# Performance work log

Measured on AMD Instinct MI355X. Metric: run time of the kernel, lower is better.

Reference implementation:

```python
import jax, jax.numpy as jnp
from jax import lax

D_MODEL = 2048
BATCH = 2
SEQ = 8192
DEPTH = 4
DEC_BATCH = 16
DEC_SEQ = 64

CHUNK = 64
N_MIXERS = 2
N_RWKV_LAYERS = (DEPTH + 1) // 2
N_GLA_LAYERS = DEPTH // 2
RWKV_HEAD = 64
RWKV_HEADS = D_MODEL // RWKV_HEAD
RWKV_DECAY_LORA = 96
RWKV_AAA_LORA = 96
RWKV_MV_LORA = 64
RWKV_GATE_LORA = 256
RWKV_GN_EPS = 64e-5
GLA_HEADS = 4
GLA_DK = D_MODEL // 2
GLA_DV = D_MODEL
GLA_HEAD_K = GLA_DK // GLA_HEADS
GLA_HEAD_V = GLA_DV // GLA_HEADS
GLA_GATE_RANK = 16
GLA_GATE_NORMALIZER = 16.0
GLA_NORM_EPS = 1e-5
FFN_HIDDEN = 5632
CONV_WIDTH = 3
NORM_EPS = 1e-6


def rmsnorm(x, g):
    xf = x.astype(jnp.float32)
    y = xf * lax.rsqrt(jnp.mean(xf * xf, axis=-1, keepdims=True) + NORM_EPS)
    return y.astype(x.dtype) * g


def _wkv7_step(S, inp):
    r, d, k, v, kk, a = inp
    sa = jnp.einsum('bhvk,bhk->bhv', S, -kk)
    S = S * d[:, :, None, :] + sa[..., None] * (kk * a)[:, :, None, :] + v[..., None] * k[:, :, None, :]
    o = jnp.einsum('bhvk,bhk->bhv', S, r)
    return S, o


def rwkv7_time_mix(x, x_prev, wkv0, v_first, vres, mix, w0, w1, w2, a0, a1, a2,
                   g1, g2, k_k, k_a, r_k, wr, wk, wv, wo, lnx_w, lnx_b):
    B, T, D = x.shape
    H, N = RWKV_HEADS, RWKV_HEAD
    xx = jnp.concatenate([x_prev[:, None, :].astype(x.dtype), x[:, :-1, :]], axis=1) - x
    xr, xw, xk, xv, xa, xg = [x + xx * mix[m] for m in range(6)]
    r = xr @ wr
    w = -jax.nn.softplus(-(w0 + jnp.tanh(xw @ w1) @ w2)) - 0.5
    k = xk @ wk
    v = xv @ wv
    if vres is None:
        v_first = v
    else:
        v0, v1, v2 = vres
        v = v + (v_first - v) * jax.nn.sigmoid(v0 + (xv @ v1) @ v2)
    a = jax.nn.sigmoid(a0 + (xa @ a1) @ a2)
    g = jax.nn.sigmoid(xg @ g1) @ g2
    kk = (k * k_k).reshape(B, T, H, N).astype(jnp.float32)
    kk = kk / jnp.maximum(jnp.sqrt(jnp.sum(kk * kk, axis=-1, keepdims=True)), 1e-12)
    k = k * (1 + (a - 1) * k_a)
    heads = lambda t: t.reshape(B, T, H, N).astype(jnp.float32)
    rh, kh, vh, ah = heads(r), heads(k), heads(v), heads(a)
    dh = jnp.exp(-jnp.exp(heads(w)))
    tmaj = lambda t: jnp.moveaxis(t, 1, 0)
    S, o = lax.scan(_wkv7_step, wkv0.astype(jnp.float32),
                    (tmaj(rh), tmaj(dh), tmaj(kh), tmaj(vh), tmaj(kk), tmaj(ah)))
    o = jnp.moveaxis(o, 0, 1)
    mu = jnp.mean(o, axis=-1, keepdims=True)
    var = jnp.mean(jnp.square(o - mu), axis=-1, keepdims=True)
    o = ((o - mu) * lax.rsqrt(var + RWKV_GN_EPS)).reshape(B, T, D).astype(x.dtype) * lnx_w + lnx_b
    bonus = (jnp.sum(rh * kh * r_k, axis=-1, keepdims=True) * vh).reshape(B, T, D).astype(x.dtype)
    out = ((o + bonus) * g) @ wo
    return out, x[:, -1, :], S.astype(wkv0.dtype), v_first


def gla_chunked(q, k, v, g, S0):
    B, H, T, DK = q.shape
    C = min(CHUNK, T)
    n = T // C
    blk = lambda t: jnp.moveaxis(t.reshape(B, H, n, C, t.shape[-1]), 2, 0)
    causal = jnp.tril(jnp.ones((C, C), dtype=bool))

    def step(S, inp):
        qc, kc, vc, gc = inp
        cum = jnp.cumsum(gc, axis=-2)
        last = cum[:, :, -1:, :]
        qe = qc * jnp.exp(cum)
        ke = kc * jnp.exp(-cum)
        scores = jnp.where(causal, jnp.einsum('bhid,bhjd->bhij', qe, ke), 0.0)
        o = jnp.einsum('bhij,bhjv->bhiv', scores, vc) + jnp.einsum('bhid,bhdv->bhiv', qe, S)
        S = S * jnp.exp(last)[:, :, 0, :, None] + jnp.einsum('bhjd,bhjv->bhdv', kc * jnp.exp(last - cum), vc)
        return S, o

    S, o = lax.scan(step, S0, (blk(q), blk(k), blk(v), blk(g)))
    o = jnp.moveaxis(o, 0, 2).reshape(B, H, T, v.shape[-1])
    return o, S


def gla_time_mix(x, S0, w_in, gk_w2, gk_b, head_norm, wo):
    B, T, D = x.shape
    proj = x @ w_in
    q, k, v, gate, lr = jnp.split(
        proj, [GLA_DK, 2 * GLA_DK, 2 * GLA_DK + GLA_DV, 2 * GLA_DK + 2 * GLA_DV], axis=-1)
    gk = jax.nn.log_sigmoid((lr @ gk_w2 + gk_b).astype(jnp.float32)) / GLA_GATE_NORMALIZER
    hk = lambda t: t.reshape(B, T, GLA_HEADS, GLA_HEAD_K).transpose(0, 2, 1, 3).astype(jnp.float32)
    qh = hk(q) * GLA_HEAD_K ** -0.5
    kh, gh = hk(k), hk(gk)
    vh = v.reshape(B, T, GLA_HEADS, GLA_HEAD_V).transpose(0, 2, 1, 3).astype(jnp.float32)
    o, S = gla_chunked(qh, kh, vh, gh, S0.astype(jnp.float32))
    o = o * lax.rsqrt(jnp.mean(o * o, axis=-1, keepdims=True) + GLA_NORM_EPS)
    o = o.transpose(0, 2, 1, 3).astype(x.dtype) * head_norm
    o = o.reshape(B, T, GLA_DV) * jax.nn.silu(gate)
    return o @ wo, S.astype(S0.dtype)


def conv_ffn(x, conv_state, w_up, conv_w, conv_b, w_down):
    T = x.shape[1]
    u = x @ w_up
    up = jnp.concatenate([conv_state.astype(u.dtype), u], axis=1)
    c = conv_b + sum(conv_w[i] * up[:, i:i + T] for i in range(CONV_WIDTH))
    val, gate = jnp.split(c, 2, axis=-1)
    return (jax.nn.silu(gate) * val) @ w_down, up[:, T:]


def run_trunk(x, shift_st, wkv_st, gla_st, conv_st, prm):
    new_shift, new_wkv, new_gla, new_conv = [], [], [], []
    v_first = None
    for i in range(DEPTH):
        h = rmsnorm(x, prm['norm_mix'][i])
        j = i // N_MIXERS
        if i % N_MIXERS == 0:
            vres = None if j == 0 else (prm['rwkv_v0'][j - 1], prm['rwkv_v1'][j - 1], prm['rwkv_v2'][j - 1])
            out, s_shift, s_wkv, v_first = rwkv7_time_mix(
                h, shift_st[j], wkv_st[j], v_first, vres, prm['rwkv_mix'][j],
                prm['rwkv_w0'][j], prm['rwkv_w1'][j], prm['rwkv_w2'][j],
                prm['rwkv_a0'][j], prm['rwkv_a1'][j], prm['rwkv_a2'][j],
                prm['rwkv_g1'][j], prm['rwkv_g2'][j], prm['rwkv_k_k'][j], prm['rwkv_k_a'][j],
                prm['rwkv_r_k'][j], prm['rwkv_wr'][j], prm['rwkv_wk'][j], prm['rwkv_wv'][j],
                prm['rwkv_wo'][j], prm['rwkv_lnx_w'][j], prm['rwkv_lnx_b'][j])
            new_shift.append(s_shift)
            new_wkv.append(s_wkv)
        else:
            out, s_gla = gla_time_mix(h, gla_st[j], prm['gla_w_in'][j], prm['gla_gk_w2'][j],
                                      prm['gla_gk_b'][j], prm['gla_head_norm'][j], prm['gla_wo'][j])
            new_gla.append(s_gla)
        x = x + out
        h = rmsnorm(x, prm['norm_ffn'][i])
        out, s_conv = conv_ffn(h, conv_st[i], prm['ffn_w_up'][i], prm['ffn_conv_w'][i],
                               prm['ffn_conv_b'][i], prm['ffn_w_down'][i])
        new_conv.append(s_conv)
        x = x + out
    y = rmsnorm(x, prm['norm_final'])
    return y, jnp.stack(new_shift), jnp.stack(new_wkv), jnp.stack(new_gla), jnp.stack(new_conv)


def setup_inputs(seed: int = 0) -> dict:
    key = jax.random.key(seed)
    ks = jax.random.split(key, 40)
    f32 = jnp.float32
    nrm = lambda k, shape, s: jax.random.normal(k, shape, f32) * s
    LA, LB, D, H, N, F2 = N_RWKV_LAYERS, N_GLA_LAYERS, D_MODEL, RWKV_HEADS, RWKV_HEAD, 2 * FFN_HIDDEN
    w_in_cols = 2 * GLA_DK + 2 * GLA_DV + GLA_GATE_RANK
    conv_shift = jnp.zeros((CONV_WIDTH, F2), f32).at[CONV_WIDTH - 1].set(1.0)
    return {
        'x_prompt': nrm(ks[0], (BATCH, SEQ, D), 1.0),
        'x_sample': nrm(ks[1], (DEC_BATCH, DEC_SEQ, D), 1.0),
        'state_rwkv_shift': nrm(ks[2], (LA, DEC_BATCH, D), 1.0),
        'state_rwkv_wkv': nrm(ks[3], (LA, DEC_BATCH, H, N, N), 0.2),
        'state_gla': nrm(ks[4], (LB, DEC_BATCH, GLA_HEADS, GLA_HEAD_K, GLA_HEAD_V), 0.1),
        'state_ffn_conv': nrm(ks[5], (DEPTH, DEC_BATCH, CONV_WIDTH - 1, F2), 1.0),
        'norm_mix': 1.0 + nrm(ks[6], (DEPTH, D), 0.02),
        'norm_ffn': 1.0 + nrm(ks[7], (DEPTH, D), 0.02),
        'norm_final': 1.0 + nrm(ks[8], (D,), 0.02),
        'rwkv_mix': jax.random.uniform(ks[9], (LA, 6, D), f32),
        'rwkv_w0': jax.random.uniform(ks[10], (LA, D), f32, -6.0, -1.0),
        'rwkv_w1': nrm(ks[11], (LA, D, RWKV_DECAY_LORA), D ** -0.5),
        'rwkv_w2': nrm(ks[12], (LA, RWKV_DECAY_LORA, D), 0.1 * RWKV_DECAY_LORA ** -0.5),
        'rwkv_a0': nrm(ks[13], (LA, D), 0.1),
        'rwkv_a1': nrm(ks[14], (LA, D, RWKV_AAA_LORA), D ** -0.5),
        'rwkv_a2': nrm(ks[15], (LA, RWKV_AAA_LORA, D), 0.1 * RWKV_AAA_LORA ** -0.5),
        'rwkv_v0': nrm(ks[16], (LA - 1, D), 0.1),
        'rwkv_v1': nrm(ks[17], (LA - 1, D, RWKV_MV_LORA), D ** -0.5),
        'rwkv_v2': nrm(ks[18], (LA - 1, RWKV_MV_LORA, D), 0.1 * RWKV_MV_LORA ** -0.5),
        'rwkv_g1': nrm(ks[19], (LA, D, RWKV_GATE_LORA), D ** -0.5),
        'rwkv_g2': nrm(ks[20], (LA, RWKV_GATE_LORA, D), RWKV_GATE_LORA ** -0.5),
        'rwkv_k_k': 0.85 + nrm(ks[21], (LA, D), 0.05),
        'rwkv_k_a': 1.0 + nrm(ks[22], (LA, D), 0.05),
        'rwkv_r_k': nrm(ks[23], (LA, H, N), 0.1),
        'rwkv_wr': nrm(ks[24], (LA, D, D), D ** -0.5),
        'rwkv_wk': nrm(ks[25], (LA, D, D), D ** -0.5),
        'rwkv_wv': nrm(ks[26], (LA, D, D), D ** -0.5),
        'rwkv_wo': nrm(ks[27], (LA, D, D), 0.5 * D ** -0.5),
        'rwkv_lnx_w': 1.0 + nrm(ks[28], (LA, D), 0.02),
        'rwkv_lnx_b': nrm(ks[29], (LA, D), 0.01),
        'gla_w_in': nrm(ks[30], (LB, D, w_in_cols), D ** -0.5),
        'gla_gk_w2': nrm(ks[31], (LB, GLA_GATE_RANK, GLA_DK), GLA_GATE_RANK ** -0.5),
        'gla_gk_b': nrm(ks[32], (LB, GLA_DK), 0.1),
        'gla_head_norm': 1.0 + nrm(ks[33], (LB, GLA_HEAD_V), 0.02),
        'gla_wo': nrm(ks[34], (LB, GLA_DV, D), 0.5 * GLA_DV ** -0.5),
        'ffn_w_up': nrm(ks[35], (DEPTH, D, F2), D ** -0.5),
        'ffn_conv_w': conv_shift + nrm(ks[36], (DEPTH, CONV_WIDTH, F2), 0.3),
        'ffn_conv_b': nrm(ks[37], (DEPTH, F2), 0.01),
        'ffn_w_down': nrm(ks[38], (DEPTH, FFN_HIDDEN, D), 0.5 * FFN_HIDDEN ** -0.5),
    }
# ... rest of the reference not shown
```

## Files before the change

### kernel.hip

```cpp
#include <hip/hip_runtime.h>
#include <hip/hip_cooperative_groups.h>
#include <cstdio>
#include <cstdint>
namespace cg = cooperative_groups;

#define LAS __attribute__((address_space(3)))
typedef unsigned short bf16_t;
typedef short bf16x8 __attribute__((ext_vector_type(8)));
typedef float f32x4 __attribute__((ext_vector_type(4)));
typedef float f32x16 __attribute__((ext_vector_type(16)));
typedef unsigned u32x4 __attribute__((ext_vector_type(4)));
typedef unsigned u32x2 __attribute__((ext_vector_type(2)));

constexpr int DM = 2048, MROWS = 17408, MPROMPT = 16384;
constexpr int FH = 5632, F2 = 11264;
constexpr int LDS_BYTES = 147456;
constexpr size_t MiB = 1u << 20;
constexpr size_t WS_WT = 1 * MiB;
constexpr size_t WS_A = 411 * MiB;
constexpr size_t WS_B = 819 * MiB;
constexpr size_t WS_VF = 1227 * MiB;
constexpr size_t WS_END = 1295 * MiB;
constexpr size_t ACT = (size_t)MROWS * DM;
constexpr size_t RW_SZ = (size_t)7168 * 2048 + (size_t)8192 * 256 + (size_t)2048 * 2048;
// ... 17 lines not shown
__device__ __forceinline__ float shx(float v, int lane, int o) { return __builtin_bit_cast(float, __builtin_amdgcn_ds_bpermute((lane ^ o) << 2, __builtin_bit_cast(int, v))); }
__device__ __forceinline__ float wave_sum(float v, int lane) {
#pragma unroll
    for (int o = 1; o < 64; o <<= 1) v += shx(v, lane, o);
    return v;
}
__device__ __forceinline__ float sum8(float v, int lane) { v += shx(v, lane, 1); v += shx(v, lane, 2); v += shx(v, lane, 4); return v; }
__device__ __forceinline__ int crow(int reg, int h) { return (reg & 3) + 8 * (reg >> 2) + 4 * h; }

namespace pg8 {
constexpr int BM = 256, BK = 64, HALF = 128, HTB = HALF * BK * 2, STAGE_BYTES = 8 * HTB, NXCD = 8, WGM = 8;
__host__ __device__ __forceinline__ int lds_byte(int r, int c) { const int st = (r >> 4) * 2 + (c >> 5), rr = r & 15, cc = c & 31, ob = rr * 64 + cc * 2; return st * 1024 + (ob ^ (((ob >> 9) & 1) << 5)); }
__host__ __device__ __forceinline__ void stage_rc(int b, int& R, int& C) { const int st = b / 1024, sb = b % 1024, swz = sb ^ (((sb >> 9) & 1) << 5); R = (st >> 1) * 16 + swz / 64; C = (st & 1) * 32 + (swz % 64) / 2; }
__host__ __device__ __forceinline__ int perm32(int rho) { const int n = rho >> 4, i = rho & 15; return 8 * (i >> 2) + 4 * n + (i & 3); }

struct Unit { int pm, pn; };
struct Gemm { const bf16_t* A; const bf16_t* Bt; int M, N, K; int mode; size_t astride; };
__device__ __forceinline__ const char* a_of(const Gemm& g, int pn) {
    int s = 0;
    if (g.mode == 1) s = pn < 8 ? 0 : pn < 16 ? 2 : pn < 24 ? 3 : pn == 24 ? 1 : pn == 25 ? 4 : pn == 26 ? 5 : 3;
    else if (g.mode == 2) s = pn >> 3;
    return (const char*)g.A + (size_t)s * g.astride;
}
struct StaticOrder {
    int nM, nN, nwg, G, c;
    __device__ void init(int M, int N, int G_, int c_) { nM = M / BM; nN = N / BM; nwg = nM * nN; G = G_; c = c_; }
    __device__ bool next(int i, Unit& u) const {
        const long L = (long)i * G + c; if (L >= nwg) return false;
        int wgid = (int)L; { const int q = nwg / NXCD, r = nwg % NXCD, xcd = wgid % NXCD, off = wgid / NXCD; wgid = (xcd < r ? xcd * (q + 1) : r * (q + 1) + (xcd - r) * q) + off; }
        const int nig = WGM * nN, gid = wgid / nig, fm = gid * WGM, gsz = (nM - fm) < WGM ? (nM - fm) : WGM;
        u.pm = fm + ((wgid % nig) % gsz); u.pn = (wgid % nig) / gsz; return true;
    }
};

template <class F> struct Epi {
    static constexpr bool PERM = true;
    F f;
    __device__ __forceinline__ void operator()(const f32x4 (&acc)[2][2][4][2], const Unit& u, int wr, int wc, int fr, int fq) const {
        { int t_ = threadIdx.x; asm volatile("" : "+v"(t_)); const int l_ = t_ & 63, w_ = __builtin_amdgcn_readfirstlane(t_ >> 6); fr = l_ & 15; fq = l_ >> 4; wr = w_ >> 2; wc = w_ & 3; }
        const int row0 = u.pm * BM + wr * 64 + fr, col0 = u.pn * BM + wc * 32 + 8 * fq;
#pragma unroll
        for (int ai = 0; ai < 2; ++ai)
#pragma unroll
            for (int m = 0; m < 4; ++m)
#pragma unroll
                for (int bj = 0; bj < 2; ++bj) f(row0 + ai * HALF + m * 16, col0 + bj * HALF, acc[ai][bj][m][0], acc[ai][bj][m][1]);
    }
};

template <class EpiT>
__device__ __forceinline__ void gemm_phase(LAS unsigned char* lds, const Gemm g, const StaticOrder& S, const EpiT& E) {
    int tid = threadIdx.x; asm volatile("" : "+v"(tid));
    const int wid = __builtin_amdgcn_readfirstlane(tid >> 6), lane = tid & 63, wr = wid >> 2, wc = wid & 3, fr = lane & 15, fq = lane >> 4;
    const int K = g.K, nt = K / BK;
    unsigned voffA[2], voffB[2];
#pragma unroll
    for (int i = 0; i < 2; ++i) { int R, C; stage_rc(tid * 16 + i * 8192, R, C); const int Rb = EpiT::PERM ? ((R & ~31) + perm32(R & 31)) : R;
        voffA[i] = (unsigned)(R * K + C) * 2u; voffB[i] = (unsigned)(Rb * K + C) * 2u; }
    const size_t kstep = (size_t)(BK * 2);
    const size_t hstep = (size_t)HALF * K * 2;
    const size_t tstep = 2 * hstep;
    const unsigned ldsw = (unsigned)wid * 1024u;
    const int aoff = lds_byte(wr * 64 + fr, fq * 8), boff = lds_byte(wc * 32 + fr, fq * 8);
#define PG8_SA(b, h) (((b) * 2 + (h)) * HTB)
#define PG8_SB(b, h) ((4 + (b) * 2 + (h)) * HTB)
#define PG8_STAGE(bufoff, gbase, voff) do { _Pragma("unroll") for (int _i = 0; _i < 2; ++_i) \
        __builtin_amdgcn_global_load_lds((const unsigned*)((const char*)(gbase) + (voff)[_i]), (LAS unsigned*)(lds + (bufoff) + ldsw + _i * 8192), 16, 0, 0); } while (0)
#define PG8_LDA(dst, b, h) do { _Pragma("unroll") for (int m = 0; m < 4; ++m) _Pragma("unroll") for (int k = 0; k < 2; ++k) dst[m][k] = *(const LAS bf16x8*)(lds + PG8_SA(b, h) + aoff + m * 2048 + k * 1024); } while (0)
#define PG8_LDB(dst, b, h) do { _Pragma("unroll") for (int n = 0; n < 2; ++n) _Pragma("unroll") for (int k = 0; k < 2; ++k) dst[n][k] = *(const LAS bf16x8*)(lds + PG8_SB(b, h) + boff + n * 2048 + k * 1024); } while (0)
// ... 3 lines not shown
#define PG8_WAIT_L(n) asm volatile("s_waitcnt lgkmcnt(" #n ")" ::: "memory")
#define PG8_BAR __builtin_amdgcn_s_barrier()
#define PG8_SCHED __builtin_amdgcn_sched_barrier(0)
    Unit cur, nxt; int ui = 0;
    if (!S.next(0, cur)) return;
    f32x4 acc[2][2][4][2];
#pragma unroll
    for (int a = 0; a < 2; ++a)
#pragma unroll
        for (int b = 0; b < 2; ++b)
#pragma unroll
            for (int m = 0; m < 4; ++m)
#pragma unroll
                for (int n = 0; n < 2; ++n) acc[a][b][m][n] = (f32x4){0.f, 0.f, 0.f, 0.f};
    bf16x8 At[4][2], B0[2][2], B1[2][2];
    const char* cA = a_of(g, cur.pn) + (size_t)cur.pm * tstep; const char* cB = (const char*)g.Bt + (size_t)cur.pn * tstep;
    PG8_STAGE(PG8_SB(0, 0), cB, voffB); PG8_STAGE(PG8_SB(0, 1), cB + hstep, voffB); PG8_STAGE(PG8_SA(0, 0), cA, voffA); PG8_STAGE(PG8_SA(0, 1), cA + hstep, voffA);
    if (wr == 1) PG8_BAR;
    PG8_WAIT_V(2); PG8_BAR;
    PG8_STAGE(PG8_SB(1, 0), cB + kstep, voffB); PG8_STAGE(PG8_SA(1, 0), cA + kstep, voffA); PG8_STAGE(PG8_SB(1, 1), cB + hstep + kstep, voffB);
    PG8_WAIT_V(6); PG8_BAR;
    for (;;) {
        const bool has_next = S.next(ui + 1, nxt);
        const char* nA = has_next ? a_of(g, nxt.pn) + (size_t)nxt.pm * tstep : cA; const char* nB = has_next ? (const char*)g.Bt + (size_t)nxt.pn * tstep : cB;
        for (int t = 0; t < nt; t += 2) {
            const bool last = (t == nt - 2);
            const char* a1 = cA + (size_t)(t + 1) * kstep;
            const char* a2 = last ? nA : cA + (size_t)(t + 2) * kstep; const char* b2 = last ? nB : cB + (size_t)(t + 2) * kstep;
            const char* a3 = a2 + kstep; const char* b3 = b2 + kstep;
            PG8_LDB(B0, 0, 0); PG8_LDB(B1, 0, 1); PG8_SCHED; PG8_LDA(At, 0, 0); PG8_STAGE(PG8_SA(1, 1), a1 + hstep, voffA);
            PG8_WAIT_V(8); PG8_WAIT_L(0); PG8_BAR; PG8_MMA(0, 0, At, B0); PG8_MMA(0, 1, At, B1); PG8_BAR; PG8_SCHED;
            PG8_LDA(At, 0, 1); PG8_STAGE(PG8_SB(0, 0), b2, voffB); PG8_STAGE(PG8_SB(0, 1), b2 + hstep, voffB); PG8_STAGE(PG8_SA(0, 0), a2, voffA);
            PG8_WAIT_V(8); PG8_WAIT_L(0); PG8_BAR; PG8_MMA(1, 0, At, B0); PG8_MMA(1, 1, At, B1); PG8_BAR; PG8_SCHED;
            PG8_LDB(B0, 1, 0); PG8_LDB(B1, 1, 1); PG8_SCHED; PG8_LDA(At, 1, 0); PG8_STAGE(PG8_SA(0, 1), a2 + hstep, voffA);
            PG8_WAIT_V(8); PG8_WAIT_L(0); PG8_BAR; PG8_MMA(0, 0, At, B0); PG8_MMA(0, 1, At, B1); PG8_BAR; PG8_SCHED;
            PG8_LDA(At, 1, 1); PG8_STAGE(PG8_SB(1, 0), b3, voffB); PG8_STAGE(PG8_SB(1, 1), b3 + hstep, voffB); PG8_STAGE(PG8_SA(1, 0), a3, voffA);
            PG8_WAIT_V(8); PG8_WAIT_L(0); PG8_BAR; PG8_MMA(1, 0, At, B0); PG8_MMA(1, 1, At, B1); PG8_BAR; PG8_SCHED;
        }
        if (wr == 0) PG8_BAR;
// ... 17 lines not shown
#undef PG8_STAGE
#undef PG8_LDA
#undef PG8_LDB
#undef PG8_MMA
#undef PG8_WAIT_V
#undef PG8_WAIT_L
#undef PG8_BAR
#undef PG8_SCHED
}
}

__device__ __forceinline__ void store8bf(bf16_t* p, f32x4 a, f32x4 b) {
    u32x4 w; w.x = cvt_pk_bf16(a[0], a[1]); w.y = cvt_pk_bf16(a[2], a[3]); w.z = cvt_pk_bf16(b[0], b[1]); w.w = cvt_pk_bf16(b[2], b[3]);
    *(u32x4*)p = w;
}
struct FRes { float* X;
    __device__ __forceinline__ void operator()(int row, int col, f32x4 a, f32x4 b) const {
        float* p = X + (size_t)row * DM + col; f32x4 x0 = *(f32x4*)p, x1 = *(f32x4*)(p + 4); *(f32x4*)p = x0 + a; *(f32x4*)(p + 4) = x1 + b; } };
struct FR1 { bf16_t *R, *K, *V, *L;
    __device__ __forceinline__ void operator()(int row, int col, f32x4 a, f32x4 b) const {
        if (col < 6144) { const int g = col >> 11; const size_t o = (size_t)row * DM + (col & 2047); if (g == 0) store8bf(R + o, a, b); else if (g == 1) store8bf(K + o, a, b); else store8bf(V + o, a, b); }
        else { const int t = (col - 6144) >> 8, c = col & 255;
            if (t == 0) { for (int i = 0; i < 4; ++i) { a[i] = 1.f - 2.f / (1.f + __expf(2.f * a[i])); b[i] = 1.f - 2.f / (1.f + __expf(2.f * b[i])); } }
            else if (t == 2) { for (int i = 0; i < 4; ++i) { a[i] = sigmoidf_(a[i]); b[i] = sigmoidf_(b[i]); } }
            store8bf(L + (size_t)t * MROWS * 256 + (size_t)row * 256 + c, a, b); } } };
__device__ __forceinline__ float decay_of(float z) { return -0.60653065971f / (1.f + __expf(-z)); }
struct FR2 { float* DD; bf16_t *AA, *GG, *VG; const float *w0, *a0, *v0;
    __device__ __forceinline__ void operator()(int row, int col, f32x4 a, f32x4 b) const {
        const int g = col >> 11, c = col & 2047; const size_t off = (size_t)row * DM + c;
        if (g == 0) { f32x4 z0 = *(const f32x4*)(w0 + c), z1 = *(const f32x4*)(w0 + c + 4); a += z0; b += z1;
            for (int i = 0; i < 4; ++i) { a[i] = decay_of(a[i]); b[i] = decay_of(b[i]); }
            *(f32x4*)(DD + off) = a; *(f32x4*)(DD + off + 4) = b; }
        else if (g == 1) { f32x4 z0 = *(const f32x4*)(a0 + c), z1 = *(const f32x4*)(a0 + c + 4); a += z0; b += z1;
            for (int i = 0; i < 4; ++i) { a[i] = sigmoidf_(a[i]); b[i] = sigmoidf_(b[i]); } store8bf(AA + off, a, b); }
        else if (g == 2) { store8bf(GG + off, a, b); }
        else { f32x4 z0 = *(const f32x4*)(v0 + c), z1 = *(const f32x4*)(v0 + c + 4); a += z0; b += z1;
            for (int i = 0; i < 4; ++i) { a[i] = sigmoidf_(a[i]); b[i] = sigmoidf_(b[i]); } store8bf(VG + off, a, b); } } };
struct FG1 { bf16_t* PROJ; float* LR;
    __device__ __forceinline__ void operator()(int row, int col, f32x4 a, f32x4 b) const {
        if (col < 6144) { if (col < 1024) { a *= 0.0625f; b *= 0.0625f; } store8bf(PROJ + (size_t)row * 6144 + col, a, b); }
        else if (col < 6160) { float* p = LR + (size_t)row * 16 + (col - 6144); *(f32x4*)p = a; *(f32x4*)(p + 4) = b; } } };
struct FUp { bf16_t* U; float* pconv; float* sconv;
    __device__ __forceinline__ void operator()(int row, int col, f32x4 a, f32x4 b) const {
        store8bf(U + (size_t)row * F2 + col, a, b);
        if (row < MPROMPT) { const int t = row & 8191; if (t >= 8190) { float* p = pconv + ((size_t)((row >> 13) * 2 + (t - 8190))) * F2 + col; *(f32x4*)p = a; *(f32x4*)(p + 4) = b; } }
        else { const int rr = row - MPROMPT, t = rr & 63; if (t >= 62) { float* p = sconv + ((size_t)((rr >> 6) * 2 + (t - 62))) * F2 + col; *(f32x4*)p = a; *(f32x4*)(p + 4) = b; } } } };

__device__ __forceinline__ void tr_item(const float* W, int K, int N, bf16_t* WT, int Kpad, int Npad, float* scr, int item, int lane) {
    const int nblk = Npad / 32, kb = item / nblk, nb = item % nblk, k0 = 64 * kb, n0 = 32 * nb;
    const int n = n0 + (lane & 31);
#pragma unroll
    for (int i = 0; i < 32; ++i) { const int kk = 2 * i + (lane >> 5); const int k = k0 + kk; scr[kk * 33 + (lane & 31)] = (k < K && n < N) ? W[(size_t)k * N + n] : 0.f; }
    asm volatile("s_waitcnt lgkmcnt(0)" ::: "memory");
    const int c = lane & 7;
#pragma unroll
    for (int j = 0; j < 4; ++j) { const int nn = (lane >> 3) + 8 * j; const float* s = scr + (8 * c) * 33 + nn;
        u32x4 o; o.x = cvt_pk_bf16(s[0 * 33], s[1 * 33]); o.y = cvt_pk_bf16(s[2 * 33], s[3 * 33]); o.z = cvt_pk_bf16(s[4 * 33], s[5 * 33]); o.w = cvt_pk_bf16(s[6 * 33], s[7 * 33]);
        *(u32x4*)(WT + (size_t)(n0 + nn) * Kpad + k0 + 8 * c) = o; }
// ... 135 lines not shown
                        if (lastrow) *((f32x4*)shout + lane + 64 * q) = h;
#pragma unroll
                        for (int m = 0; m < 6; ++m) {
                            const f32x4 mx = *((const f32x4*)(mix + (size_t)m * DM) + lane + 64 * q);
                            const f32x4 o = h + dlt * mx;
                            u32x2 w; w.x = cvt_pk_bf16(o[0], o[1]); w.y = cvt_pk_bf16(o[2], o[3]);
                            *((u32x2*)(HB + (size_t)m * ACT + (size_t)row * DM) + lane + 64 * q) = w;
                        }
                    }
                }
            }
            fast_grid_barrier((unsigned*)ldp(tab, 40), tab);
            {
                BASES RWKV_PTRS
                pg8::Gemm g{HB, W1, MROWS, jl == 0 ? 6912 : 7168, 2048, 1, ACT * 2};
                pg8::StaticOrder S; S.init(g.M, g.N, G, (int)blockIdx.x);
                pg8::Epi<FR1> E{FR1{Rb, Kb, Vb, Lb}};
                pg8::gemm_phase(ldsl, g, S, E);
            }
            fast_grid_barrier((unsigned*)ldp(tab, 40), tab);
            {
                BASES RWKV_PTRS
                pg8::Gemm g{Lb, W2, MROWS, jl == 0 ? 6144 : 8192, 256, 2, (size_t)MROWS * 256 * 2};
                pg8::StaticOrder S; S.init(g.M, g.N, G, (int)blockIdx.x);
                pg8::Epi<FR2> E{FR2{DD, AA, GG, VG, IN(10) + (size_t)jl * DM, IN(13) + (size_t)jl * DM, IN(16) + (size_t)(jl > 0 ? jl - 1 : 0) * DM}};
                pg8::gemm_phase(ldsl, g, S, E);
            }
            fast_grid_barrier((unsigned*)ldp(tab, 40), tab);
            {
                PHASE_IDS BASES RWKV_PTRS
                float* Obuf = (float*)(RA + 272 * MiB); float* RK = (float*)(RB + 204 * MiB); float* DTg = (float*)(RB + 208 * MiB);
                const float* k_k = IN(21) + (size_t)jl * DM; const float* k_a = IN(22) + (size_t)jl * DM; const float* r_k = IN(23) + (size_t)jl * DM;
                const int l32 = lane & 31, hl = lane >> 5;
#define S1_BAR do { asm volatile("s_waitcnt lgkmcnt(0)" ::: "memory"); __builtin_amdgcn_s_barrier(); asm volatile("" ::: "memory"); } while (0)
                const int st = tid >> 3, c0 = (tid & 7) * 8;
                u32x4 pr_, pk_, pv_, pa_, pvf_ = (u32x4){0u, 0u, 0u, 0u}, pvg_ = (u32x4){0u, 0u, 0u, 0u}; f32x4 pd0_, pd1_;
#define S1_FETCH(it) do { const size_t _off = (size_t)(((it) >> 5) * 64 + st) * DM + ((it) & 31) * 64 + c0; \
                    pr_ = *(const u32x4*)(Rb + _off); pk_ = *(const u32x4*)(Kb + _off); pv_ = *(const u32x4*)(Vb + _off); pa_ = *(const u32x4*)(AA + _off); \
                    pd0_ = *(const f32x4*)(DD + _off); pd1_ = *(const f32x4*)(DD + _off + 4); \
// ... 306 lines not shown
#pragma unroll
                            for (int i = 0; i < 8; ++i) v[i] = v[i] + (vf[i] - v[i]) * vg[i]; }
                        const float rk = RK[(size_t)(r0 + st) * 32 + h];
                        float y[8];
#pragma unroll
                        for (int i = 0; i < 8; ++i) y[i] = (o[i] * rstd * lnw[col + i] + lnb[col + i] + rk * v[i]) * g8[i];
                        *(u32x4*)(Y + off) = pack8(y);
                    }
                    __syncthreads();
                }
            }
            fast_grid_barrier((unsigned*)ldp(tab, 40), tab);
            {
                BASES RWKV_PTRS
                pg8::Gemm g{Y, WO, MROWS, 2048, 2048, 0, 0};
                pg8::StaticOrder S; S.init(g.M, g.N, G, (int)blockIdx.x);
                pg8::Epi<FRes> E{FRes{X}};
                pg8::gemm_phase(ldsl, g, S, E);
            }
            fast_grid_barrier((unsigned*)ldp(tab, 40), tab);
        } else {
            { PHASE_IDS BASES GLA_PTRS
            const float* gmix = IN(6) + (size_t)layer * DM;
            for (int row = gw; row < MROWS; row += NGW) {
                const f32x4* xr = (const f32x4*)(X + (size_t)row * DM) + lane; f32x4 x[8]; float ss = 0.f;
#pragma unroll
                for (int q = 0; q < 8; ++q) { x[q] = xr[64 * q]; ss += x[q][0] * x[q][0] + x[q][1] * x[q][1] + x[q][2] * x[q][2] + x[q][3] * x[q][3]; }
                const float rs = rsqrtf(wave_sum(ss, lane) * (1.f / DM) + 1e-6f);
#pragma unroll
                for (int q = 0; q < 8; ++q) { const f32x4 gg = *((const f32x4*)gmix + lane + 64 * q); const f32x4 h = x[q] * rs * gg;
                    u32x2 w; w.x = cvt_pk_bf16(h[0], h[1]); w.y = cvt_pk_bf16(h[2], h[3]); *((u32x2*)(H + (size_t)row * DM) + lane + 64 * q) = w; }
            } }
            fast_grid_barrier((unsigned*)ldp(tab, 40), tab);
            {
                BASES GLA_PTRS
                pg8::Gemm g{H, GI, MROWS, 6400, 2048, 0, 0};
                pg8::StaticOrder S; S.init(g.M, g.N, G, (int)blockIdx.x);
                pg8::Epi<FG1> E{FG1{PROJ, LR}};
                pg8::gemm_phase(ldsl, g, S, E);
            }
            fast_grid_barrier((unsigned*)ldp(tab, 40), tab);
            {
                PHASE_IDS BASES GLA_PTRS
                float* lrS = (float*)lds;
                float* w2S = (float*)(lds + 4096);
                float* totS = (float*)(lds + 20480);
                bf16_t* qeS = (bf16_t*)(lds + 22528);
                bf16_t* keS = (bf16_t*)(lds + 22528 + 33792);
                bf16_t* vS = qeS;
                const float* gw2 = IN(31) + (size_t)jl * 16 * 1024; const float* gkb = IN(32) + (size_t)jl * 1024;
#pragma unroll 1
                for (int it = blockIdx.x; it < 1088; it += G) {
// ... 22 lines not shown
                    {
                        const float t0 = totS[d], t1 = totS[256 + d]; const float last = t0 + t1, offc = half ? t0 : 0.f;
                        if (half == 0) EL[base * 256 + d] = __expf(last);
                        unsigned kdp[16];
#pragma unroll
                        for (int tt = 0; tt < 32; tt += 2) {
                            float kd2[2];
#pragma unroll
                            for (int e = 0; e < 2; ++e) {
                                const int t = half * 32 + tt + e; const float cum = cumv[tt + e] + offc;
                                const size_t po = (size_t)(r0 + t) * 6144 + h * 256 + d;
                                const float q = bf2f(PROJ[po]), k = bf2f(PROJ[po + 1024]);
                                const float qe = q * __expf(cum), ke = k * __expf(-cum); kd2[e] = k * __expf(last - cum);
                                const unsigned pq = cvt_pk_bf16(qe, ke);
                                qeS[t * 264 + d] = (bf16_t)(pq & 0xffffu); keS[t * 264 + d] = (bf16_t)(pq >> 16);
                                QE[(size_t)(r0 + t) * 1024 + h * 256 + d] = (bf16_t)(pq & 0xffffu);
                            }
                            kdp[tt >> 1] = cvt_pk_bf16(kd2[0], kd2[1]);
                        }
                        u32x4* kdst = (u32x4*)(KDT + (base * 256 + d) * 64 + half * 32);
                        kdst[0] = (u32x4){kdp[0], kdp[1], kdp[2], kdp[3]}; kdst[1] = (u32x4){kdp[4], kdp[5], kdp[6], kdp[7]};
                        kdst[2] = (u32x4){kdp[8], kdp[9], kdp[10], kdp[11]}; kdst[3] = (u32x4){kdp[12], kdp[13], kdp[14], kdp[15]};
                    }
                    __syncthreads();
                    if (wave < 4) {
                        const int mi = wave >> 1, ni = wave & 1, l32 = lane & 31, hl = lane >> 5;
                        f32x16 cacc;
#pragma unroll
                        for (int i = 0; i < 16; ++i) cacc[i] = 0.f;
#pragma unroll
                        for (int kk = 0; kk < 16; ++kk) {
// ... 32 lines not shown
                    const bool prompt = u < 128; int b, h, s, cg0, nch, row0;
                    if (prompt) { b = u >> 6; h = (u >> 4) & 3; s = u & 15; cg0 = b * 128; nch = 128; row0 = b * 8192; }
                    else { const int su = u - 128; b = su >> 6; h = (su >> 4) & 3; s = su & 15; cg0 = 256 + b; nch = 1; row0 = MPROMPT + b * 64; }
                    f32x16 S;
                    if (prompt) {
#pragma unroll
                        for (int i = 0; i < 16; ++i) S[i] = 0.f;
                    } else {
                        const float* s0 = IN(4) + ((((size_t)jl * 16 + b) * 4 + h) * 256) * 512;
#pragma unroll
                        for (int i = 0; i < 16; ++i) S[i] = s0[(size_t)(32 * wave + crow(i, hl)) * 512 + 32 * s + l32];
                    }
                    const int mtw = wave & 1, ksw = wave >> 1;
                    bf16x8 ka[4], vb[4], qf[2][2], scf; f32x4 el[4];
#define GL_LD_Q(cc) do { const size_t _base = (size_t)(cg0 + (cc)) * 4 + h; const int _r0 = row0 + (cc) * 64; const bf16_t* _sc = SC + _base * 4096; \
                        _Pragma("unroll") for (int mt = 0; mt < 2; ++mt) _Pragma("unroll") for (int s2 = 0; s2 < 2; ++s2) { const bf16_t* _pq = QE + (size_t)(_r0 + mt * 32 + l32) * 1024 + h * 256 + 32 * wave + 16 * s2 + 4 * hl; \
                            const u32x2 _lo = *(const u32x2*)_pq, _hi = *(const u32x2*)(_pq + 8); qf[mt][s2] = __builtin_bit_cast(bf16x8, (u32x4){_lo.x, _lo.y, _hi.x, _hi.y}); } \
                        scf = *(const bf16x8*)(_sc + (mtw * 32 + l32) * 64 + 16 * ksw + 8 * hl); } while (0)
#define GL_LD_E(cc) do { const size_t _base = (size_t)(cg0 + (cc)) * 4 + h; \
                        _Pragma("unroll") for (int g = 0; g < 4; ++g) el[g] = *(const f32x4*)(EL + _base * 256 + 32 * wave + 8 * g + 4 * hl); } while (0)
#define GL_LD_K(cc) do { const size_t _base = (size_t)(cg0 + (cc)) * 4 + h; const bf16_t* _kdt = KDT + _base * 256 * 64; const bf16_t* _vt = VT + _base * 512 * 64; \
                        _Pragma("unroll") for (int ks = 0; ks < 4; ++ks) { ka[ks] = *(const bf16x8*)(_kdt + (32 * wave + l32) * 64 + 16 * ks + 8 * hl); vb[ks] = *(const bf16x8*)(_vt + (32 * s + l32) * 64 + 16 * ks + 8 * hl); } } while (0)
                    GL_LD_Q(0); GL_LD_E(0); GL_LD_K(0);
#pragma unroll 1
                    for (int c = 0; c < nch; ++c) {
                        const int r0 = row0 + c * 64; const int cn = (c + 1 < nch) ? c + 1 : c;
                        u32x4 sp0, sp1;
                        sp0.x = cvt_pk_bf16(S[0], S[1]); sp0.y = cvt_pk_bf16(S[2], S[3]); sp0.z = cvt_pk_bf16(S[4], S[5]); sp0.w = cvt_pk_bf16(S[6], S[7]);
                        sp1.x = cvt_pk_bf16(S[8], S[9]); sp1.y = cvt_pk_bf16(S[10], S[11]); sp1.z = cvt_pk_bf16(S[12], S[13]); sp1.w = cvt_pk_bf16(S[14], S[15]);
                        const bf16x8 sb0 = __builtin_bit_cast(bf16x8, sp0), sb1 = __builtin_bit_cast(bf16x8, sp1);
                        const bf16x8 vbw = ksw == 0 ? vb[0] : ksw == 1 ? vb[1] : ksw == 2 ? vb[2] : vb[3];
// ... 40 lines not shown
                        float ss = a[0] * a[0] + a[1] * a[1] + a[2] * a[2] + a[3] * a[3] + b[0] * b[0] + b[1] * b[1] + b[2] * b[2] + b[3] * b[3];
                        const float rs = rsqrtf(wave_sum(ss, lane) * (1.f / 512.f) + 1e-5f);
                        float gt[8]; unpack8(*(const u32x4*)(PROJ + (size_t)row * 6144 + 4096 + h * 512 + lane * 8), gt);
                        const f32x4 n0 = *(const f32x4*)(hn + lane * 8), n1 = *(const f32x4*)(hn + lane * 8 + 4);
                        float y[8];
#pragma unroll
                        for (int i = 0; i < 4; ++i) { y[i] = a[i] * rs * n0[i] * (gt[i] * sigmoidf_(gt[i])); y[4 + i] = b[i] * rs * n1[i] * (gt[4 + i] * sigmoidf_(gt[4 + i])); }
                        *(u32x4*)(Y + (size_t)row * DM + h * 512 + lane * 8) = pack8(y);
                    }
                }
            }
            fast_grid_barrier((unsigned*)ldp(tab, 40), tab);
            {
                BASES GLA_PTRS
                pg8::Gemm g{Y, GO, MROWS, 2048, 2048, 0, 0};
                pg8::StaticOrder S; S.init(g.M, g.N, G, (int)blockIdx.x);
                pg8::Epi<FRes> E{FRes{X}};
                pg8::gemm_phase(ldsl, g, S, E);
            }
            fast_grid_barrier((unsigned*)ldp(tab, 40), tab);
        }
        {
            { PHASE_IDS BASES FFN_PTRS
            const float* gf = IN(7) + (size_t)layer * DM;
            for (int row = gw; row < MROWS; row += NGW) {
                const f32x4* xr = (const f32x4*)(X + (size_t)row * DM) + lane; f32x4 x[8]; float ss = 0.f;
#pragma unroll
                for (int q = 0; q < 8; ++q) { x[q] = xr[64 * q]; ss += x[q][0] * x[q][0] + x[q][1] * x[q][1] + x[q][2] * x[q][2] + x[q][3] * x[q][3]; }
                const float rs = rsqrtf(wave_sum(ss, lane) * (1.f / DM) + 1e-6f);
#pragma unroll
                for (int q = 0; q < 8; ++q) { const f32x4 gg = *((const f32x4*)gf + lane + 64 * q); const f32x4 h = x[q] * rs * gg;
                    u32x2 w; w.x = cvt_pk_bf16(h[0], h[1]); w.y = cvt_pk_bf16(h[2], h[3]); *((u32x2*)(H + (size_t)row * DM) + lane + 64 * q) = w; }
            } }
            fast_grid_barrier((unsigned*)ldp(tab, 40), tab);
            {
                BASES FFN_PTRS
                pg8::Gemm g{H, WU, MROWS, F2, 2048, 0, 0};
                pg8::StaticOrder S; S.init(g.M, g.N, G, (int)blockIdx.x);
                pg8::Epi<FUp> E{FUp{U, OUTP + O_PCONV + (size_t)layer * 2 * 2 * F2, OUTP + O_SCONV + (size_t)layer * 16 * 2 * F2}};
                pg8::gemm_phase(ldsl, g, S, E);
            }
            fast_grid_barrier((unsigned*)ldp(tab, 40), tab);
            {
                PHASE_IDS BASES FFN_PTRS
                const float* cw = IN(36) + (size_t)layer * 3 * F2; const float* cb = IN(37) + (size_t)layer * F2;
                const float* cst = IN(5) + (size_t)layer * 16 * 2 * F2;
#pragma unroll 1
                for (int it = gtid; it < 544 * 704; it += NT) {
                    const int rc = it / 704, c8 = it - rc * 704, col = c8 * 8, r0 = rc * 32;
                    int t0, len, b; bool prompt; row_info(r0, t0, len, b, prompt);
                    float wv[3][8], wg[3][8], bv[8], bg[8];
#pragma unroll
                    for (int k = 0; k < 3; ++k) { const f32x4 a = *(const f32x4*)(cw + (size_t)k * F2 + col), a2 = *(const f32x4*)(cw + (size_t)k * F2 + col + 4);
// ... 30 lines not shown
                        for (int i = 0; i < 8; ++i) {
                            const float cv = bv[i] + wv[0][i] * v2[i] + wv[1][i] * v1[i] + wv[2][i] * v0[i];
                            const float cg_ = bg[i] + wg[0][i] * g2_[i] + wg[1][i] * g1_[i] + wg[2][i] * g0[i];
                            y[i] = cg_ * sigmoidf_(cg_) * cv;
                            v2[i] = v1[i]; v1[i] = v0[i]; g2_[i] = g1_[i]; g1_[i] = g0[i];
                        }
                        *(u32x4*)(HID + (size_t)(r0 + r) * FH + col) = pack8(y);
                      }
                    }
                }
            }
            fast_grid_barrier((unsigned*)ldp(tab, 40), tab);
            {
                BASES FFN_PTRS
                pg8::Gemm g{HID, WD, MROWS, 2048, FH, 0, 0};
                pg8::StaticOrder S; S.init(g.M, g.N, G, (int)blockIdx.x);
                pg8::Epi<FRes> E{FRes{X}};
                pg8::gemm_phase(ldsl, g, S, E);
            }
            fast_grid_barrier((unsigned*)ldp(tab, 40), tab);
        }
    }
    {
        PHASE_IDS BASES
        const float* gn = IN(8);
        for (int row = gw; row < MROWS; row += NGW) {
            f32x4* xr = (f32x4*)(X + (size_t)row * DM) + lane; f32x4 x[8]; float ss = 0.f;
#pragma unroll
            for (int q = 0; q < 8; ++q) { x[q] = xr[64 * q]; ss += x[q][0] * x[q][0] + x[q][1] * x[q][1] + x[q][2] * x[q][2] + x[q][3] * x[q][3]; }
            const float rs = rsqrtf(wave_sum(ss, lane) * (1.f / DM) + 1e-6f);
#pragma unroll
            for (int q = 0; q < 8; ++q) { const f32x4 gg = *((const f32x4*)gn + lane + 64 * q); xr[64 * q] = x[q] * rs * gg; }
        }
// ... 27 lines not shown
```

Before: 13.42 ms.

## Split-K the tail tiles of residual GEMMs and re-layout GLA QE buffer

The persistent GEMM scheduler can now split the final partial wave of output tiles along K into four parts. Each part writes fp32 partial sums to a scratch buffer, and a reduction pass after an extra grid barrier adds them into the residual stream. This targets wave-quantisation idle time in the N=2048 output projections and the FFN down projection. It costs an extra grid barrier, scratch traffic and a reduction phase. Separately, the GLA QE intermediate is stored in a chunk/head-blocked layout so the later loads are contiguous.

```diff
diff --git a/kernel.hip b/kernel.hip
--- a/kernel.hip
+++ b/kernel.hip
@@ -55,7 +55,7 @@
 __host__ __device__ __forceinline__ void stage_rc(int b, int& R, int& C) { const int st = b / 1024, sb = b % 1024, swz = sb ^ (((sb >> 9) & 1) << 5); R = (st >> 1) * 16 + swz / 64; C = (st & 1) * 32 + (swz % 64) / 2; }
 __host__ __device__ __forceinline__ int perm32(int rho) { const int n = rho >> 4, i = rho & 15; return 8 * (i >> 2) + 4 * n + (i & 3); }
 
-struct Unit { int pm, pn; };
+struct Unit { int pm, pn, kofs, knt, split; };
 struct Gemm { const bf16_t* A; const bf16_t* Bt; int M, N, K; int mode; size_t astride; };
 __device__ __forceinline__ const char* a_of(const Gemm& g, int pn) {
     int s = 0;
@@ -64,13 +64,20 @@
     return (const char*)g.A + (size_t)s * g.astride;
 }
 struct StaticOrder {
-    int nM, nN, nwg, G, c;
-    __device__ void init(int M, int N, int G_, int c_) { nM = M / BM; nN = N / BM; nwg = nM * nN; G = G_; c = c_; }
-    __device__ bool next(int i, Unit& u) const {
-        const long L = (long)i * G + c; if (L >= nwg) return false;
-        int wgid = (int)L; { const int q = nwg / NXCD, r = nwg % NXCD, xcd = wgid % NXCD, off = wgid / NXCD; wgid = (xcd < r ? xcd * (q + 1) : r * (q + 1) + (xcd - r) * q) + off; }
+    int nM, nN, nwg, G, c, nFull, S, ntK, total;
+    __device__ __forceinline__ void init(int M, int N, int G_, int c_, int K = 0, int S_ = 1) { nM = M / BM; nN = N / BM; nwg = nM * nN; G = G_; c = c_; ntK = K / BK;
+        nFull = (nwg / G) * G; S = S_; if (S_ <= 1 || nFull == nwg) { S = 1; nFull = nwg; } total = nFull + (nwg - nFull) * S; }
+    __device__ __forceinline__ bool next(int i, Unit& u) const {
+        const long L = (long)i * G + c; if (L >= total) return false;
+        int wgid;
+        if (L < nFull) { wgid = (int)L; u.kofs = 0; u.knt = ntK; u.split = 0; }
+        else { const int j = (int)L - nFull; wgid = nFull + j / S; const int part = j % S; u.knt = ntK / S; u.kofs = part * u.knt * BK; u.split = 1 + part * 32 + j / S; }
+        tile_pmpn(wgid, u.pm, u.pn); return true;
+    }
+    __device__ __forceinline__ void tile_pmpn(int wgid, int& pm, int& pn) const {
+        { const int q = nwg / NXCD, r = nwg % NXCD, xcd = wgid % NXCD, off = wgid / NXCD; wgid = (xcd < r ? xcd * (q + 1) : r * (q + 1) + (xcd - r) * q) + off; }
         const int nig = WGM * nN, gid = wgid / nig, fm = gid * WGM, gsz = (nM - fm) < WGM ? (nM - fm) : WGM;
-        u.pm = fm + ((wgid % nig) % gsz); u.pn = (wgid % nig) / gsz; return true;
+        pm = fm + ((wgid % nig) % gsz); pn = (wgid % nig) / gsz;
     }
 };
 
@@ -85,7 +92,7 @@
 #pragma unroll
             for (int m = 0; m < 4; ++m)
 #pragma unroll
-                for (int bj = 0; bj < 2; ++bj) f(row0 + ai * HALF + m * 16, col0 + bj * HALF, acc[ai][bj][m][0], acc[ai][bj][m][1]);
+                for (int bj = 0; bj < 2; ++bj) f(row0 + ai * HALF + m * 16, col0 + bj * HALF, acc[ai][bj][m][0], acc[ai][bj][m][1], u.split);
     }
 };
 
@@ -93,7 +100,7 @@
 __device__ __forceinline__ void gemm_phase(LAS unsigned char* lds, const Gemm g, const StaticOrder& S, const EpiT& E) {
     int tid = threadIdx.x; asm volatile("" : "+v"(tid));
     const int wid = __builtin_amdgcn_readfirstlane(tid >> 6), lane = tid & 63, wr = wid >> 2, wc = wid & 3, fr = lane & 15, fq = lane >> 4;
-    const int K = g.K, nt = K / BK;
+    const int K = g.K;
     unsigned voffA[2], voffB[2];
 #pragma unroll
     for (int i = 0; i < 2; ++i) { int R, C; stage_rc(tid * 16 + i * 8192, R, C); const int Rb = EpiT::PERM ? ((R & ~31) + perm32(R & 31)) : R;
@@ -127,7 +134,7 @@
 #pragma unroll
                 for (int n = 0; n < 2; ++n) acc[a][b][m][n] = (f32x4){0.f, 0.f, 0.f, 0.f};
     bf16x8 At[4][2], B0[2][2], B1[2][2];
-    const char* cA = a_of(g, cur.pn) + (size_t)cur.pm * tstep; const char* cB = (const char*)g.Bt + (size_t)cur.pn * tstep;
+    const char* cA = a_of(g, cur.pn) + (size_t)cur.pm * tstep + (size_t)cur.kofs * 2; const char* cB = (const char*)g.Bt + (size_t)cur.pn * tstep + (size_t)cur.kofs * 2;
     PG8_STAGE(PG8_SB(0, 0), cB, voffB); PG8_STAGE(PG8_SB(0, 1), cB + hstep, voffB); PG8_STAGE(PG8_SA(0, 0), cA, voffA); PG8_STAGE(PG8_SA(0, 1), cA + hstep, voffA);
     if (wr == 1) PG8_BAR;
     PG8_WAIT_V(2); PG8_BAR;
@@ -135,7 +142,8 @@
     PG8_WAIT_V(6); PG8_BAR;
     for (;;) {
         const bool has_next = S.next(ui + 1, nxt);
-        const char* nA = has_next ? a_of(g, nxt.pn) + (size_t)nxt.pm * tstep : cA; const char* nB = has_next ? (const char*)g.Bt + (size_t)nxt.pn * tstep : cB;
+        const char* nA = has_next ? a_of(g, nxt.pn) + (size_t)nxt.pm * tstep + (size_t)nxt.kofs * 2 : cA; const char* nB = has_next ? (const char*)g.Bt + (size_t)nxt.pn * tstep + (size_t)nxt.kofs * 2 : cB;
+        const int nt = cur.knt;
         for (int t = 0; t < nt; t += 2) {
             const bool last = (t == nt - 2);
             const char* a1 = cA + (size_t)(t + 1) * kstep;
@@ -183,11 +191,13 @@
     u32x4 w; w.x = cvt_pk_bf16(a[0], a[1]); w.y = cvt_pk_bf16(a[2], a[3]); w.z = cvt_pk_bf16(b[0], b[1]); w.w = cvt_pk_bf16(b[2], b[3]);
     *(u32x4*)p = w;
 }
-struct FRes { float* X;
-    __device__ __forceinline__ void operator()(int row, int col, f32x4 a, f32x4 b) const {
-        float* p = X + (size_t)row * DM + col; f32x4 x0 = *(f32x4*)p, x1 = *(f32x4*)(p + 4); *(f32x4*)p = x0 + a; *(f32x4*)(p + 4) = x1 + b; } };
+struct FRes { float* X; float* PART;
+    __device__ __forceinline__ void operator()(int row, int col, f32x4 a, f32x4 b, int split) const {
+        float* p = X + (size_t)row * DM + col;
+        if (split) { float* q = PART + (size_t)(split - 1) * 65536 + (row & 255) * 256 + (col & 255); *(f32x4*)q = a; *(f32x4*)(q + 4) = b; }
+        else { f32x4 x0 = *(f32x4*)p, x1 = *(f32x4*)(p + 4); *(f32x4*)p = x0 + a; *(f32x4*)(p + 4) = x1 + b; } } };
 struct FR1 { bf16_t *R, *K, *V, *L;
-    __device__ __forceinline__ void operator()(int row, int col, f32x4 a, f32x4 b) const {
+    __device__ __forceinline__ void operator()(int row, int col, f32x4 a, f32x4 b, int) const {
         if (col < 6144) { const int g = col >> 11; const size_t o = (size_t)row * DM + (col & 2047); if (g == 0) store8bf(R + o, a, b); else if (g == 1) store8bf(K + o, a, b); else store8bf(V + o, a, b); }
         else { const int t = (col - 6144) >> 8, c = col & 255;
             if (t == 0) { for (int i = 0; i < 4; ++i) { a[i] = 1.f - 2.f / (1.f + __expf(2.f * a[i])); b[i] = 1.f - 2.f / (1.f + __expf(2.f * b[i])); } }
@@ -195,7 +205,7 @@
             store8bf(L + (size_t)t * MROWS * 256 + (size_t)row * 256 + c, a, b); } } };
 __device__ __forceinline__ float decay_of(float z) { return -0.60653065971f / (1.f + __expf(-z)); }
 struct FR2 { float* DD; bf16_t *AA, *GG, *VG; const float *w0, *a0, *v0;
-    __device__ __forceinline__ void operator()(int row, int col, f32x4 a, f32x4 b) const {
+    __device__ __forceinline__ void operator()(int row, int col, f32x4 a, f32x4 b, int) const {
         const int g = col >> 11, c = col & 2047; const size_t off = (size_t)row * DM + c;
         if (g == 0) { f32x4 z0 = *(const f32x4*)(w0 + c), z1 = *(const f32x4*)(w0 + c + 4); a += z0; b += z1;
             for (int i = 0; i < 4; ++i) { a[i] = decay_of(a[i]); b[i] = decay_of(b[i]); }
@@ -206,11 +216,11 @@
         else { f32x4 z0 = *(const f32x4*)(v0 + c), z1 = *(const f32x4*)(v0 + c + 4); a += z0; b += z1;
             for (int i = 0; i < 4; ++i) { a[i] = sigmoidf_(a[i]); b[i] = sigmoidf_(b[i]); } store8bf(VG + off, a, b); } } };
 struct FG1 { bf16_t* PROJ; float* LR;
-    __device__ __forceinline__ void operator()(int row, int col, f32x4 a, f32x4 b) const {
+    __device__ __forceinline__ void operator()(int row, int col, f32x4 a, f32x4 b, int) const {
         if (col < 6144) { if (col < 1024) { a *= 0.0625f; b *= 0.0625f; } store8bf(PROJ + (size_t)row * 6144 + col, a, b); }
         else if (col < 6160) { float* p = LR + (size_t)row * 16 + (col - 6144); *(f32x4*)p = a; *(f32x4*)(p + 4) = b; } } };
 struct FUp { bf16_t* U; float* pconv; float* sconv;
-    __device__ __forceinline__ void operator()(int row, int col, f32x4 a, f32x4 b) const {
+    __device__ __forceinline__ void operator()(int row, int col, f32x4 a, f32x4 b, int) const {
         store8bf(U + (size_t)row * F2 + col, a, b);
         if (row < MPROMPT) { const int t = row & 8191; if (t >= 8190) { float* p = pconv + ((size_t)((row >> 13) * 2 + (t - 8190))) * F2 + col; *(f32x4*)p = a; *(f32x4*)(p + 4) = b; } }
         else { const int rr = row - MPROMPT, t = rr & 63; if (t >= 62) { float* p = sconv + ((size_t)((rr >> 6) * 2 + (t - 62))) * F2 + col; *(f32x4*)p = a; *(f32x4*)(p + 4) = b; } } } };
@@ -376,7 +386,7 @@
             {
                 BASES RWKV_PTRS
                 pg8::Gemm g{HB, W1, MROWS, jl == 0 ? 6912 : 7168, 2048, 1, ACT * 2};
-                pg8::StaticOrder S; S.init(g.M, g.N, G, (int)blockIdx.x);
+                pg8::StaticOrder S; S.init(g.M, g.N, G, (int)blockIdx.x, g.K, 1);
                 pg8::Epi<FR1> E{FR1{Rb, Kb, Vb, Lb}};
                 pg8::gemm_phase(ldsl, g, S, E);
             }
@@ -384,7 +394,7 @@
             {
                 BASES RWKV_PTRS
                 pg8::Gemm g{Lb, W2, MROWS, jl == 0 ? 6144 : 8192, 256, 2, (size_t)MROWS * 256 * 2};
-                pg8::StaticOrder S; S.init(g.M, g.N, G, (int)blockIdx.x);
+                pg8::StaticOrder S; S.init(g.M, g.N, G, (int)blockIdx.x, g.K, 1);
                 pg8::Epi<FR2> E{FR2{DD, AA, GG, VG, IN(10) + (size_t)jl * DM, IN(13) + (size_t)jl * DM, IN(16) + (size_t)(jl > 0 ? jl - 1 : 0) * DM}};
                 pg8::gemm_phase(ldsl, g, S, E);
             }
@@ -721,9 +731,20 @@
             {
                 BASES RWKV_PTRS
                 pg8::Gemm g{Y, WO, MROWS, 2048, 2048, 0, 0};
-                pg8::StaticOrder S; S.init(g.M, g.N, G, (int)blockIdx.x);
-                pg8::Epi<FRes> E{FRes{X}};
+                pg8::StaticOrder S; S.init(g.M, g.N, G, (int)blockIdx.x, g.K, 4);
+                pg8::Epi<FRes> E{FRes{X, (float*)(RA + 272 * MiB)}};
                 pg8::gemm_phase(ldsl, g, S, E);
+                fast_grid_barrier((unsigned*)ldp(tab, 40), tab);
+                {
+                    PHASE_IDS
+                    const float* PART = (const float*)(RA + 272 * MiB); const int ntail = S.nwg - S.nFull;
+                    if (S.S > 1) for (int idx = gtid; idx < ntail * 16384; idx += NT) {
+                        const int tl = idx >> 14, r = (idx >> 6) & 255, c4 = idx & 63; int pm, pn; S.tile_pmpn(S.nFull + tl, pm, pn);
+                        f32x4* xp = (f32x4*)(X + (size_t)(pm * 256 + r) * DM + pn * 256 + c4 * 4); f32x4 acc = *xp;
+#pragma unroll
+                        for (int part = 0; part < 4; ++part) acc += *(const f32x4*)(PART + (size_t)(part * 32 + tl) * 65536 + r * 256 + c4 * 4);
+                        *xp = acc; }
+                }
             }
             fast_grid_barrier((unsigned*)ldp(tab, 40), tab);
         } else {
@@ -742,7 +763,7 @@
             {
                 BASES GLA_PTRS
                 pg8::Gemm g{H, GI, MROWS, 6400, 2048, 0, 0};
-                pg8::StaticOrder S; S.init(g.M, g.N, G, (int)blockIdx.x);
+                pg8::StaticOrder S; S.init(g.M, g.N, G, (int)blockIdx.x, g.K, 1);
                 pg8::Epi<FG1> E{FG1{PROJ, LR}};
                 pg8::gemm_phase(ldsl, g, S, E);
             }
@@ -795,7 +816,7 @@
                                 const float qe = q * __expf(cum), ke = k * __expf(-cum); kd2[e] = k * __expf(last - cum);
                                 const unsigned pq = cvt_pk_bf16(qe, ke);
                                 qeS[t * 264 + d] = (bf16_t)(pq & 0xffffu); keS[t * 264 + d] = (bf16_t)(pq >> 16);
-                                QE[(size_t)(r0 + t) * 1024 + h * 256 + d] = (bf16_t)(pq & 0xffffu);
+                                QE[((base * 8 + (d >> 5)) * 64 + t) * 32 + (d & 31)] = (bf16_t)(pq & 0xffffu);
                             }
                             kdp[tt >> 1] = cvt_pk_bf16(kd2[0], kd2[1]);
                         }
@@ -858,7 +879,7 @@
                     const int mtw = wave & 1, ksw = wave >> 1;
                     bf16x8 ka[4], vb[4], qf[2][2], scf; f32x4 el[4];
 #define GL_LD_Q(cc) do { const size_t _base = (size_t)(cg0 + (cc)) * 4 + h; const int _r0 = row0 + (cc) * 64; const bf16_t* _sc = SC + _base * 4096; \
-                        _Pragma("unroll") for (int mt = 0; mt < 2; ++mt) _Pragma("unroll") for (int s2 = 0; s2 < 2; ++s2) { const bf16_t* _pq = QE + (size_t)(_r0 + mt * 32 + l32) * 1024 + h * 256 + 32 * wave + 16 * s2 + 4 * hl; \
+                        _Pragma("unroll") for (int mt = 0; mt < 2; ++mt) _Pragma("unroll") for (int s2 = 0; s2 < 2; ++s2) { const bf16_t* _pq = QE + ((_base * 8 + wave) * 64 + mt * 32 + l32) * 32 + 16 * s2 + 4 * hl; \
                             const u32x2 _lo = *(const u32x2*)_pq, _hi = *(const u32x2*)(_pq + 8); qf[mt][s2] = __builtin_bit_cast(bf16x8, (u32x4){_lo.x, _lo.y, _hi.x, _hi.y}); } \
                         scf = *(const bf16x8*)(_sc + (mtw * 32 + l32) * 64 + 16 * ksw + 8 * hl); } while (0)
 #define GL_LD_E(cc) do { const size_t _base = (size_t)(cg0 + (cc)) * 4 + h; \
@@ -929,9 +950,20 @@
             {
                 BASES GLA_PTRS
                 pg8::Gemm g{Y, GO, MROWS, 2048, 2048, 0, 0};
-                pg8::StaticOrder S; S.init(g.M, g.N, G, (int)blockIdx.x);
-                pg8::Epi<FRes> E{FRes{X}};
+                pg8::StaticOrder S; S.init(g.M, g.N, G, (int)blockIdx.x, g.K, 4);
+                pg8::Epi<FRes> E{FRes{X, (float*)(RA + 272 * MiB)}};
                 pg8::gemm_phase(ldsl, g, S, E);
+                fast_grid_barrier((unsigned*)ldp(tab, 40), tab);
+                {
+                    PHASE_IDS
+                    const float* PART = (const float*)(RA + 272 * MiB); const int ntail = S.nwg - S.nFull;
+                    if (S.S > 1) for (int idx = gtid; idx < ntail * 16384; idx += NT) {
+                        const int tl = idx >> 14, r = (idx >> 6) & 255, c4 = idx & 63; int pm, pn; S.tile_pmpn(S.nFull + tl, pm, pn);
+                        f32x4* xp = (f32x4*)(X + (size_t)(pm * 256 + r) * DM + pn * 256 + c4 * 4); f32x4 acc = *xp;
+#pragma unroll
+                        for (int part = 0; part < 4; ++part) acc += *(const f32x4*)(PART + (size_t)(part * 32 + tl) * 65536 + r * 256 + c4 * 4);
+                        *xp = acc; }
+                }
             }
             fast_grid_barrier((unsigned*)ldp(tab, 40), tab);
         }
@@ -951,7 +983,7 @@
             {
                 BASES FFN_PTRS
                 pg8::Gemm g{H, WU, MROWS, F2, 2048, 0, 0};
-                pg8::StaticOrder S; S.init(g.M, g.N, G, (int)blockIdx.x);
+                pg8::StaticOrder S; S.init(g.M, g.N, G, (int)blockIdx.x, g.K, 1);
                 pg8::Epi<FUp> E{FUp{U, OUTP + O_PCONV + (size_t)layer * 2 * 2 * F2, OUTP + O_SCONV + (size_t)layer * 16 * 2 * F2}};
                 pg8::gemm_phase(ldsl, g, S, E);
             }
@@ -1012,9 +1044,20 @@
             {
                 BASES FFN_PTRS
                 pg8::Gemm g{HID, WD, MROWS, 2048, FH, 0, 0};
-                pg8::StaticOrder S; S.init(g.M, g.N, G, (int)blockIdx.x);
-                pg8::Epi<FRes> E{FRes{X}};
+                pg8::StaticOrder S; S.init(g.M, g.N, G, (int)blockIdx.x, g.K, 4);
+                pg8::Epi<FRes> E{FRes{X, (float*)(RA + 272 * MiB)}};
                 pg8::gemm_phase(ldsl, g, S, E);
+                fast_grid_barrier((unsigned*)ldp(tab, 40), tab);
+                {
+                    PHASE_IDS
+                    const float* PART = (const float*)(RA + 272 * MiB); const int ntail = S.nwg - S.nFull;
+                    if (S.S > 1) for (int idx = gtid; idx < ntail * 16384; idx += NT) {
+                        const int tl = idx >> 14, r = (idx >> 6) & 255, c4 = idx & 63; int pm, pn; S.tile_pmpn(S.nFull + tl, pm, pn);
+                        f32x4* xp = (f32x4*)(X + (size_t)(pm * 256 + r) * DM + pn * 256 + c4 * 4); f32x4 acc = *xp;
+#pragma unroll
+                        for (int part = 0; part < 4; ++part) acc += *(const f32x4*)(PART + (size_t)(part * 32 + tl) * 65536 + r * 256 + c4 * 4);
+                        *xp = acc; }
+                }
             }
             fast_grid_barrier((unsigned*)ldp(tab, 40), tab);
         }
```

After: 12.98 ms. 1.03x faster.
